# Kernel optimization log

Measured on AMD Instinct MI355X. Metric: run time of the kernel, lower is better.

## Reference

```python
"""Hybrid bidirectional encoder trunk: DEPTH residual layers, each a single pre-RMSNorm mixer sub-layer with three parallel token-mixer branches fed by one combined input projection.

Branches: (A) bidirectional HGRN2 gated linear recurrence with state expansion in chunkwise form, (B) chunked gMLP spatial-gating unit over 128-position chunks, (C) +-128 windowed grouped-query attention with QK-norm, rotary and per-head sink logits in banded blocks.
Each branch output is multiplied by its own SiLU gate path, projected to D_MODEL, merged with per-channel sigmoid gates computed from the normalised input, and passed through one output projection.

Inputs: x (BATCH, SEQ, D_MODEL) float32 plus per-layer parameters stacked on a leading DEPTH axis.
Output: (BATCH, SEQ, D_MODEL).
"""
import jax, jax.numpy as jnp
from jax import lax
import numpy as np

D_MODEL = 1024
BATCH = 4
SEQ = 8192
DEPTH = 4

HG_HEADS = 4
HG_DK = 128
HG_DV = 128
HG_CHUNK = 64
HG_QK = HG_HEADS * HG_DK
HG_W = HG_HEADS * HG_DV
SG_GROUPS = 4
SG_CHUNK = 128
SG_W = 512
SG_GW = SG_W // SG_GROUPS
AT_QHEADS = 8
AT_KVHEADS = 2
AT_HD = 64
AT_WINDOW = 128
AT_BLOCK = 128
AT_W = AT_QHEADS * AT_HD
AT_KVW = AT_KVHEADS * AT_HD
ROPE_THETA = 10000.0
N_BRANCH = 3
EPS = 1e-6
N_IN = 3 * HG_QK + 2 * HG_W + 3 * SG_W + 2 * AT_W + 2 * AT_KVW + N_BRANCH * D_MODEL


def _split_sizes():
    return [HG_QK, HG_QK, HG_QK, HG_W, HG_W, SG_W, SG_W, SG_W,
            AT_W, AT_KVW, AT_KVW, AT_W, D_MODEL, D_MODEL, D_MODEL]


def rms_norm(x, g):
    xf = x.astype(jnp.float32)
    y = xf * lax.rsqrt(jnp.mean(xf * xf, axis=-1, keepdims=True) + EPS)
    return (y * g.astype(jnp.float32)).astype(x.dtype)


def layer_norm(x, g, b):
    xf = x.astype(jnp.float32)
    mu = jnp.mean(xf, axis=-1, keepdims=True)
    var = jnp.mean(jnp.square(xf - mu), axis=-1, keepdims=True)
    y = (xf - mu) * lax.rsqrt(var + EPS) * g.astype(jnp.float32) + b.astype(jnp.float32)
    return y.astype(x.dtype)


def rope_tables(L):
    half = AT_HD // 2
    inv_freq = ROPE_THETA ** (-jnp.arange(half, dtype=jnp.float32) / half)
    ang = jnp.arange(L, dtype=jnp.float32)[:, None] * inv_freq[None, :]
    return jnp.cos(ang)[None, :, None, :], jnp.sin(ang)[None, :, None, :]


def apply_rope(x, cos, sin):
    x1, x2 = jnp.split(x.astype(jnp.float32), 2, axis=-1)
    y = jnp.concatenate([x1 * cos - x2 * sin, x2 * cos + x1 * sin], axis=-1)
    return y.astype(x.dtype)


def hgrn2_gates(a, lb):
    a = a.astype(jnp.float32)
    log_f = jnp.logaddexp(jnp.log(lb), jnp.log1p(-lb) + jax.nn.log_sigmoid(a))
    k = (1.0 - lb) * jax.nn.sigmoid(-a)
    return log_f, k


def hgrn2_bidirectional(q, a_fwd, a_bwd, i, lb):
    B, L, _ = q.shape
    H, C = HG_HEADS, HG_CHUNK
    n_chunks = L // C
    lf_f, k_f = hgrn2_gates(a_fwd, lb[0])
    lf_b, k_b = hgrn2_gates(a_bwd, lb[1])

    def heads(t, d):
        return t.astype(jnp.float32).reshape(B, L, H, d)

    qh, vh = heads(q, HG_DK), heads(i, HG_DV)
    q2 = jnp.concatenate([qh, qh[:, ::-1]], axis=2)
    v2 = jnp.concatenate([vh, vh[:, ::-1]], axis=2)
    k2 = jnp.concatenate([heads(k_f, HG_DK), heads(k_b, HG_DK)[:, ::-1]], axis=2)
    lf2 = jnp.concatenate([heads(lf_f, HG_DK), heads(lf_b, HG_DK)[:, ::-1]], axis=2)

    def to_chunks(t):
        return t.reshape(B, n_chunks, C, 2 * H, t.shape[-1]).transpose(1, 0, 3, 2, 4)

    tri = jnp.tril(jnp.ones((C, C), dtype=bool))

    def step(S, xs):
        qc, kc, vc, lfc = xs
        b = jnp.cumsum(lfc, axis=2)
        diff = b[:, :, :, None, :] - b[:, :, None, :, :]
        decay = jnp.exp(jnp.where(tri[None, None, :, :, None], diff, -jnp.inf))
        scores = jnp.einsum('bhtd,bhtsd,bhsd->bhts', qc, decay, kc)
        o = jnp.einsum('bhts,bhsv->bhtv', scores, vc) + jnp.einsum('bhtd,bhdv->bhtv', qc * jnp.exp(b), S)
        b_end = b[:, :, -1, :]
        S_new = jnp.exp(b_end)[..., None] * S + jnp.einsum(
            'bhsd,bhsv->bhdv', kc * jnp.exp(b_end[:, :, None, :] - b), vc)
        return S_new, o

    S0 = jnp.zeros((B, 2 * H, HG_DK, HG_DV), jnp.float32)
    _, o = lax.scan(step, S0, (to_chunks(q2), to_chunks(k2), to_chunks(v2), to_chunks(lf2)))
    o = o.transpose(1, 0, 3, 2, 4).reshape(B, L, 2 * H, HG_DV)
    return o[:, :, :H] + o[:, ::-1, H:]


def spatial_gating(u, v, ln_g, ln_b, w_s, b_s):
    B, L, _ = u.shape
    vn = layer_norm(v, ln_g, ln_b).reshape(B, L // SG_CHUNK, SG_CHUNK, SG_GROUPS, SG_GW)
    mixed = jnp.einsum('gts,bnsgc->bntgc', w_s, vn) + b_s.T[None, None, :, :, None]
    return u * mixed.reshape(B, L, SG_W)


def window_attention(q, k, v, sink):
    B, L, _, _ = q.shape
    nb = L // AT_BLOCK
    G = AT_QHEADS // AT_KVHEADS
    qb = q.reshape(B, nb, AT_BLOCK, AT_KVHEADS, G, AT_HD)
    pad = ((0, 0), (AT_BLOCK, AT_BLOCK), (0, 0), (0, 0))

    def band(t):
        tp = jnp.pad(t, pad).reshape(B, nb + 2, AT_BLOCK, AT_KVHEADS, AT_HD)
        return jnp.concatenate([tp[:, :-2], tp[:, 1:-1], tp[:, 2:]], axis=2)

    kw, vw = band(k), band(v)
    blk = jnp.arange(nb)[:, None] * AT_BLOCK
    qpos = blk + jnp.arange(AT_BLOCK)[None, :]
    kpos = blk - AT_BLOCK + jnp.arange(3 * AT_BLOCK)[None, :]
    rel = kpos[:, None, :] - qpos[:, :, None]
    mask = (jnp.abs(rel) <= AT_WINDOW) & ((kpos >= 0) & (kpos < L))[:, None, :]
    s = jnp.einsum('bnqhgd,bnkhd->bnhgqk', qb, kw).astype(jnp.float32) * (AT_HD ** -0.5)
    s = jnp.where(mask[None, :, None, None], s, -jnp.inf)
    sk = sink.astype(jnp.float32).reshape(AT_KVHEADS, G)[None, None, :, :, None, None]
    m = jnp.maximum(jnp.max(s, axis=-1, keepdims=True), sk)
    p = jnp.exp(s - m)
    w = p / (jnp.sum(p, axis=-1, keepdims=True) + jnp.exp(sk - m))
    o = jnp.einsum('bnhgqk,bnkhd->bnqhgd', w.astype(v.dtype), vw)
    return o.reshape(B, L, AT_W)


def setup_inputs(seed: int = 0) -> dict:
    key = jax.random.key(seed)
    ks = jax.random.split(key, 16)
    f32 = jnp.float32
    nrm = lambda k, shape, scale: jax.random.normal(k, shape, f32) * scale
    return {
        'x': jax.random.normal(ks[0], (BATCH, SEQ, D_MODEL), f32),
        'w_in': nrm(ks[1], (DEPTH, D_MODEL, N_IN), D_MODEL ** -0.5),
        'norm_gain': 1.0 + nrm(ks[2], (DEPTH, D_MODEL), 0.02),
        'lb_logits': nrm(ks[3], (DEPTH, 2 * HG_QK), 1.0),
        'hg_norm_gain': 1.0 + nrm(ks[4], (DEPTH, HG_HEADS, HG_DV), 0.02),
        'sg_ln_gain': 1.0 + nrm(ks[5], (DEPTH, SG_W), 0.02),
        'sg_ln_bias': nrm(ks[6], (DEPTH, SG_W), 0.02),
        'w_spatial': nrm(ks[7], (DEPTH, SG_GROUPS, SG_CHUNK, SG_CHUNK), SG_CHUNK ** -0.5),
        'b_spatial': 1.0 + nrm(ks[8], (DEPTH, SG_GROUPS, SG_CHUNK), 0.02),
        'q_norm_gain': 1.0 + nrm(ks[9], (DEPTH, AT_HD), 0.02),
        'k_norm_gain': 1.0 + nrm(ks[10], (DEPTH, AT_HD), 0.02),
        'sink_logits': nrm(ks[11], (DEPTH, AT_QHEADS), 0.5),
        'w_branch_a': nrm(ks[12], (DEPTH, HG_W, D_MODEL), HG_W ** -0.5),
        'w_branch_b': nrm(ks[13], (DEPTH, SG_W, D_MODEL), SG_W ** -0.5),
        'w_branch_c': nrm(ks[14], (DEPTH, AT_W, D_MODEL), AT_W ** -0.5),
        'w_out': nrm(ks[15], (DEPTH, D_MODEL, D_MODEL), D_MODEL ** -0.5),
    }


def reference(x, w_in, norm_gain, lb_logits, hg_norm_gain, sg_ln_gain, sg_ln_bias, w_spatial, b_spatial,
              q_norm_gain, k_norm_gain, sink_logits, w_branch_a, w_branch_b, w_branch_c, w_out):
    B, L, _ = x.shape
    cos, sin = rope_tables(L)
    split_at = np.cumsum(_split_sizes())[:-1].tolist()
    p_lb = jax.nn.softmax(lb_logits.astype(jnp.float32), axis=0)
    lower = jnp.maximum(jnp.cumsum(p_lb, axis=0) - p_lb[0:1], 0.0).reshape(DEPTH, 2, HG_QK)

    for l in range(DEPTH):
        h = rms_norm(x, norm_gain[l])
        proj = jnp.einsum('bld,dn->bln', h, w_in[l])
        (qa, fa_f, fa_b, ia, za, ub, vb, zb, qc, kc, vc, zc,
         g_a, g_b, g_c) = jnp.split(proj, split_at, axis=-1)

        ya = hgrn2_bidirectional(qa, fa_f, fa_b, ia, lower[l]).astype(x.dtype)
        ya = rms_norm(ya, hg_norm_gain[l]).reshape(B, L, HG_W) * jax.nn.silu(za)

        yb = spatial_gating(jax.nn.gelu(ub), jax.nn.gelu(vb), sg_ln_gain[l], sg_ln_bias[l],
                            w_spatial[l], b_spatial[l]) * jax.nn.silu(zb)

        qh = apply_rope(rms_norm(qc.reshape(B, L, AT_QHEADS, AT_HD), q_norm_gain[l]), cos, sin)
        kh = apply_rope(rms_norm(kc.reshape(B, L, AT_KVHEADS, AT_HD), k_norm_gain[l]), cos, sin)
        vh = vc.reshape(B, L, AT_KVHEADS, AT_HD)
        yc = window_attention(qh, kh, vh, sink_logits[l]) * jax.nn.silu(zc)

        merged = (jax.nn.sigmoid(g_a) * jnp.einsum('blw,wd->bld', ya, w_branch_a[l])
                  + jax.nn.sigmoid(g_b) * jnp.einsum('blw,wd->bld', yb, w_branch_b[l])
                  + jax.nn.sigmoid(g_c) * jnp.einsum('blw,wd->bld', yc, w_branch_c[l]))
        x = x + jnp.einsum('bld,de->ble', merged, w_out[l])
    return x
```

## Files before the change

kernel.hip:

```cpp
#include <hip/hip_runtime.h>
#include <hip/hip_cooperative_groups.h>
#include <cstdio>
namespace cg = cooperative_groups;

#define LAS __attribute__((address_space(3)))
#define DI __device__ __forceinline__
typedef unsigned short bf16_t;
typedef short bf16x8 __attribute__((ext_vector_type(8)));
typedef short bf16x4 __attribute__((ext_vector_type(4)));
typedef float f32x4 __attribute__((ext_vector_type(4)));
typedef float f32x2 __attribute__((ext_vector_type(2)));
typedef unsigned u32x4 __attribute__((ext_vector_type(4)));
typedef unsigned u32x2 __attribute__((ext_vector_type(2)));
typedef __bf16 bfv2 __attribute__((ext_vector_type(2)));

constexpr int T_TOK = 32768, SEQ = 8192, DM = 1024, DEPTH = 4;
constexpr int NP = 5376;
constexpr int NIN = 8448;
constexpr float EPS = 1e-6f;
constexpr int C_QA = 0, C_IA = 512, C_LFF = 1024, C_LFB = 1536, C_ZA = 2048, C_UB = 2560, C_ZB = 3072, C_VB = 3584,
              C_QC = 4096, C_ZC = 4608, C_KC = 5120, C_VC = 5248;
constexpr int C_MERGED = 1024;
constexpr int C_GSCR = 3072;

// ... 214 lines not shown
            for (int j = 0; j < 8; ++j) { const float f = lbv[j] + (1.0f - lbv[j]) * fsigmoid(v[j]); hh[j] = f2h(fmaxf(__builtin_amdgcn_logf(f), -43.0f)); }
            w.x = hh[0] | ((unsigned)hh[1] << 16); w.y = hh[2] | ((unsigned)hh[3] << 16); w.z = hh[4] | ((unsigned)hh[5] << 16); w.w = hh[6] | ((unsigned)hh[7] << 16);
          } else {
            if (act == 1) {
#pragma unroll
              for (int j = 0; j < 8; ++j) v[j] = fsilu(v[j]);
            } else if (act == 2) {
#pragma unroll
              for (int j = 0; j < 8; ++j) v[j] = fgelu(v[j]);
            }
            w.x = pk_bf16(v[0], v[1]); w.y = pk_bf16(v[2], v[3]); w.z = pk_bf16(v[4], v[5]); w.w = pk_bf16(v[6], v[7]);
          }
          *(u32x4*)(P + (size_t)(row0 + ai * HALF + m * 16) * NP + col0) = w;
          asm volatile("" ::: "memory");
        }
    }
  }
};
struct EpiMerge {
  bf16_t* P; const float* ssq; unsigned char* scr;
  template <int MODE>
  DI void run(const f32x4 (&acc)[2][2][4][2], const GUnit& u, int wr, int wc, int fr, int fq, const LAS unsigned char* lds) const {
    const int row0 = u.pm * BM + wr * 64 + fr;
    unsigned voff = (unsigned)((wr * 4 + wc) * 64 + fq * 16 + fr) * 8u; asm volatile("" : "+v"(voff));
#pragma unroll
    for (int ai = 0; ai < 2; ++ai) {
      u32x2 g[4][2]; u32x4 mm[4][2];
      if (MODE >= 1) {
#pragma unroll
        for (int m = 0; m < 4; ++m)
#pragma unroll
          for (int bj = 0; bj < 2; ++bj) { const int q = (ai * 4 + m) * 2 + bj;
            g[m][bj] = *(const u32x2*)((scr + 131072 + q * 4096) + voff);
            if (MODE >= 2) mm[m][bj] = *(const u32x4*)((scr + q * 8192) + voff * 2u); }
      }
#pragma unroll
      for (int m = 0; m < 4; ++m) {
        const int r = row0 + ai * HALF + m * 16;
        float rsv = 0.f; if (MODE == 0) rsv = row_rs_lds(lds, wr * 64 + fr + ai * HALF + m * 16, fq) * -1.4426950408889634f;
#pragma unroll
        for (int bj = 0; bj < 2; ++bj) {
          const int q = (ai * 4 + m) * 2 + bj;
          u32x2* gp = (u32x2*)((scr + 131072 + q * 4096) + voff); u32x4* mp = (u32x4*)((scr + q * 8192) + voff * 2u);
          if (MODE == 0) {
            u32x2 w = {0u, 0u};
#pragma unroll
            for (int j = 0; j < 4; ++j) {
              w.x |= (unsigned)__float2uint_rn(__builtin_amdgcn_rcpf(__builtin_fmaf(__builtin_amdgcn_exp2f(acc[ai][bj][m][0][j] * rsv), 1.0f / 255.0f, 1.0f / 255.0f))) << (8 * j);
              w.y |= (unsigned)__float2uint_rn(__builtin_amdgcn_rcpf(__builtin_fmaf(__builtin_amdgcn_exp2f(acc[ai][bj][m][1][j] * rsv), 1.0f / 255.0f, 1.0f / 255.0f))) << (8 * j); }
            *gp = w;
          } else {
            const u32x2 gg = g[m][bj];
            float v[8];
#pragma unroll
            for (int j = 0; j < 4; ++j) { v[j] = acc[ai][bj][m][0][j] * ((float)((gg.x >> (8 * j)) & 0xffu) * (1.0f / 255.0f)); v[4 + j] = acc[ai][bj][m][1][j] * ((float)((gg.y >> (8 * j)) & 0xffu) * (1.0f / 255.0f)); }
            if (MODE >= 2) { const u32x4 mv = mm[m][bj];
              v[0] += bflo(mv.x); v[1] += bfhi(mv.x); v[2] += bflo(mv.y); v[3] += bfhi(mv.y); v[4] += bflo(mv.z); v[5] += bfhi(mv.z); v[6] += bflo(mv.w); v[7] += bfhi(mv.w); }
            u32x4 w; w.x = pk_bf16(v[0], v[1]); w.y = pk_bf16(v[2], v[3]); w.z = pk_bf16(v[4], v[5]); w.w = pk_bf16(v[6], v[7]);
            if (MODE == 3) *(u32x4*)(P + (size_t)r * NP + C_MERGED + u.pn * BM + bj * HALF + wc * 32 + 8 * fq) = w;
            else *mp = w;
          }
        }
      }
      asm volatile("" ::: "memory");
    }
  }
  DI void operator()(const f32x4 (&acc)[2][2][4][2], const GUnit& u, int wr, int wc, int fr, int fq, const LAS unsigned char* lds) const {
    if (u.mode == 0) run<0>(acc, u, wr, wc, fr, fq, lds); else if (u.mode == 1) run<1>(acc, u, wr, wc, fr, fq, lds); else if (u.mode == 2) run<2>(acc, u, wr, wc, fr, fq, lds); else run<3>(acc, u, wr, wc, fr, fq, lds);
  }
};
struct EpiOut {
  const float* XI; float* XO; bf16_t* XB; float* ssqn; int first, lastl;
  DI void operator()(const f32x4 (&acc)[2][2][4][2], const GUnit& u, int wr, int wc, int fr, int fq, const LAS unsigned char*) const {
    const int row0 = u.pm * BM + wr * 64 + fr;
#pragma unroll
    for (int ai = 0; ai < 2; ++ai)
#pragma unroll
      for (int mh = 0; mh < 2; ++mh) {
        f32x4 xa[2][2], xb2[2][2];
        if (first) {
#pragma unroll
          for (int mm = 0; mm < 2; ++mm)
#pragma unroll
            for (int bj = 0; bj < 2; ++bj) { const float* xi = XI + (size_t)(row0 + ai * HALF + (mh * 2 + mm) * 16) * DM + u.pn * BM + bj * HALF + wc * 32 + 8 * fq; xa[mm][bj] = *(const f32x4*)xi; xb2[mm][bj] = *(const f32x4*)(xi + 4); }
        } else {
          u32x4 xw[2][2];
#pragma unroll
          for (int mm = 0; mm < 2; ++mm)
#pragma unroll
            for (int bj = 0; bj < 2; ++bj) xw[mm][bj] = *(const u32x4*)(XB + (size_t)(row0 + ai * HALF + (mh * 2 + mm) * 16) * DM + u.pn * BM + bj * HALF + wc * 32 + 8 * fq);
#pragma unroll
          for (int mm = 0; mm < 2; ++mm)
#pragma unroll
            for (int bj = 0; bj < 2; ++bj) { xa[mm][bj] = (f32x4){bflo(xw[mm][bj].x), bfhi(xw[mm][bj].x), bflo(xw[mm][bj].y), bfhi(xw[mm][bj].y)}; xb2[mm][bj] = (f32x4){bflo(xw[mm][bj].z), bfhi(xw[mm][bj].z), bflo(xw[mm][bj].w), bfhi(xw[mm][bj].w)}; }
        }
#pragma unroll
        for (int mm = 0; mm < 2; ++mm) {
          const int m = mh * 2 + mm;
          const int r = row0 + ai * HALF + m * 16; float ss = 0.f;
#pragma unroll
          for (int bj = 0; bj < 2; ++bj) {
            const int col0 = u.pn * BM + bj * HALF + wc * 32 + 8 * fq;
            f32x4 x0 = xa[mm][bj] + acc[ai][bj][m][0], x1 = xb2[mm][bj] + acc[ai][bj][m][1];
            if (lastl) { float* xp = XO + (size_t)r * DM + col0; *(f32x4*)xp = x0; *(f32x4*)(xp + 4) = x1; }
            else {
              u32x4 w; w.x = pk_bf16(x0[0], x0[1]); w.y = pk_bf16(x0[2], x0[3]); w.z = pk_bf16(x1[0], x1[1]); w.w = pk_bf16(x1[2], x1[3]);
              *(u32x4*)(XB + (size_t)r * DM + col0) = w;
              ss += (x0[0] * x0[0] + x0[1] * x0[1]) + (x0[2] * x0[2] + x0[3] * x0[3]) + (x1[0] * x1[0] + x1[1] * x1[1]) + (x1[2] * x1[2] + x1[3] * x1[3]);
            }
          }
          if (!lastl) { ss += __shfl_xor(ss, 16); ss += __shfl_xor(ss, 32);
            if (fq == 0) ssqn[(size_t)r * 16 + u.pn * 4 + wc] = ss; }
        }
        asm volatile("" ::: "memory");
      }
  }
};

DI int inproj_orig_col(int n) {
  const int mb = n >> 7, w = n & 127; int ob;
  if (mb < 4) ob = mb; else if (mb < 8) ob = mb + 8; else if (mb < 16) ob = mb - 4; else if (mb < 24) ob = mb;
  else if (mb < 28) ob = mb + 4; else if (mb < 32) ob = mb - 4; else if (mb < 36) ob = mb; else if (mb < 40) ob = mb + 2; else ob = mb - 4;
  return ob * 128 + w;
}
DI void convert_w(const float* W, int ldw, int K, bf16_t* Wt, int Nn, int mapmode, int colbase, const float* gain, long gtid, long gthreads) {
  const long ntask = (long)Nn * (K / 8);
  for (long task0 = gtid; task0 < ntask; task0 += 2 * gthreads) {
    float v[2][8]; int k8s[2], ns[2]; bool ok[2];
#pragma unroll
    for (int u = 0; u < 2; ++u) {
      const long task = task0 + u * gthreads; ok[u] = task < ntask; const long tk = ok[u] ? task : task0;
      const int k8 = (int)(tk / Nn), n = (int)(tk - (long)k8 * Nn); k8s[u] = k8; ns[u] = n;
      const int oc = mapmode ? inproj_orig_col(n) : colbase + n;
#pragma unroll
      for (int i = 0; i < 8; ++i) v[u][i] = W[(size_t)(k8 * 8 + i) * ldw + oc];
    }
#pragma unroll
    for (int u = 0; u < 2; ++u) {
      const int k8 = k8s[u], n = ns[u];
      if (gain) { const f32x4 g0 = *(const f32x4*)(gain + k8 * 8), g1 = *(const f32x4*)(gain + k8 * 8 + 4);
#pragma unroll
        for (int i = 0; i < 4; ++i) { v[u][i] *= g0[i]; v[u][4 + i] *= g1[i]; } }
      u32x4 w; w.x = pk_bf16(v[u][0], v[u][1]); w.y = pk_bf16(v[u][2], v[u][3]); w.z = pk_bf16(v[u][4], v[u][5]); w.w = pk_bf16(v[u][6], v[u][7]);
      if (ok[u]) *(u32x4*)(Wt + (size_t)n * K + k8 * 8) = w;
    }
  }
}

typedef short s16x4 __attribute__((ext_vector_type(4)));
DI bf16x8 tr_pair(const LAS bf16_t* p0, const LAS bf16_t* p1) {
  const s16x4 a = __builtin_amdgcn_ds_read_tr16_b64_v4i16((LAS s16x4*)p0), b = __builtin_amdgcn_ds_read_tr16_b64_v4i16((LAS s16x4*)p1);
  return (bf16x8){a[0], a[1], a[2], a[3], b[0], b[1], b[2], b[3]};
}
constexpr int SG_LD = 272;
DI void sgu_item(LAS unsigned char* lds, const Params& p, int l, int item) {
  bf16_t* P = (bf16_t*)(p.ws + WS_PROJ);
  const int tid = opaque_tid(), wid = __builtin_amdgcn_readfirstlane(tid >> 6), lane = tid & 63, fr = lane & 15, fq = lane >> 4;
  const size_t tok0 = (size_t)item * 128;
  LAS float* stat = (LAS float*)lds;
  LAS bf16_t* vn = (LAS bf16_t*)(lds + 1024);
  LAS float* lng = (LAS float*)(lds + 1024 + 128 * SG_LD * 2); LAS float* lnb = lng + 512;
  __syncthreads();
  lng[tid] = p.sg_g[l * 512 + tid]; lnb[tid] = p.sg_b[l * 512 + tid];
  {
    u32x4 w[16];
#pragma unroll
    for (int i = 0; i < 16; ++i) w[i] = *(const u32x4*)(P + (tok0 + wid * 16 + i) * NP + C_VB + lane * 8);
#pragma unroll
    for (int i = 0; i < 16; ++i) {
      const float v[8] = {fgelu(bflo(w[i].x)), fgelu(bfhi(w[i].x)), fgelu(bflo(w[i].y)), fgelu(bfhi(w[i].y)), fgelu(bflo(w[i].z)), fgelu(bfhi(w[i].z)), fgelu(bflo(w[i].w)), fgelu(bfhi(w[i].w))};
      float sm = 0.f;
#pragma unroll
      for (int j = 0; j < 8; ++j) sm += v[j];
#pragma unroll
      for (int o = 32; o >= 1; o >>= 1) sm += __shfl_xor(sm, o);
      const float mu = sm * (1.0f / 512.0f); float q = 0.f;
#pragma unroll
      for (int j = 0; j < 8; ++j) { const float d = v[j] - mu; q += d * d; }
#pragma unroll
      for (int o = 32; o >= 1; o >>= 1) q += __shfl_xor(q, o);
      if (lane == 0) { stat[(wid * 16 + i) * 2] = mu; stat[(wid * 16 + i) * 2 + 1] = rsqrtf(q * (1.0f / 512.0f) + EPS); }
    }
  }
  __syncthreads();
  const int s_row = tid >> 2, cq = tid & 3;
  const float mu = stat[s_row * 2], rstd = stat[s_row * 2 + 1];
  for (int hf = 0; hf < 2; ++hf) {
    {
      u32x4 w[8];
#pragma unroll
      for (int o = 0; o < 8; ++o) w[o] = *(const u32x4*)(P + (tok0 + s_row) * NP + C_VB + hf * 256 + cq * 64 + o * 8);
#pragma unroll
      for (int o = 0; o < 8; ++o) {
        const int c0 = hf * 256 + cq * 64 + o * 8;
        const f32x4 g0 = *(const LAS f32x4*)(lng + c0), g1 = *(const LAS f32x4*)(lng + c0 + 4), b0 = *(const LAS f32x4*)(lnb + c0), b1 = *(const LAS f32x4*)(lnb + c0 + 4);
        u32x4 r;
        r.x = pk_bf16((fgelu(bflo(w[o].x)) - mu) * rstd * g0[0] + b0[0], (fgelu(bfhi(w[o].x)) - mu) * rstd * g0[1] + b0[1]);
        r.y = pk_bf16((fgelu(bflo(w[o].y)) - mu) * rstd * g0[2] + b0[2], (fgelu(bfhi(w[o].y)) - mu) * rstd * g0[3] + b0[3]);
        r.z = pk_bf16((fgelu(bflo(w[o].z)) - mu) * rstd * g1[0] + b1[0], (fgelu(bfhi(w[o].z)) - mu) * rstd * g1[1] + b1[1]);
        r.w = pk_bf16((fgelu(bflo(w[o].w)) - mu) * rstd * g1[2] + b1[2], (fgelu(bfhi(w[o].w)) - mu) * rstd * g1[3] + b1[3]);
        *(LAS u32x4*)(vn + s_row * SG_LD + cq * 64 + o * 8) = r;
      }
    }
    __syncthreads();
    const int t = wid * 16 + fr;
#pragma unroll
    for (int gg = 0; gg < 2; ++gg) {
      const int g = hf * 2 + gg;
      const float* wrow = p.w_sp + (((size_t)l * 4 + g) * 128 + t) * 128;
      bf16x8 bfrag[4];
      f32x4 wa[4], wb[4];
#pragma unroll
      for (int kk = 0; kk < 4; ++kk) { wa[kk] = *(const f32x4*)(wrow + kk * 32 + fq * 4); wb[kk] = *(const f32x4*)(wrow + kk * 32 + 16 + fq * 4); }
      const float bias = p.b_sp[((size_t)l * 4 + g) * 128 + t];
      u32x2 uu[8], zz[8];
#pragma unroll
      for (int ct = 0; ct < 8; ++ct) { const size_t off = (tok0 + t) * NP + g * 128 + ct * 16 + fq * 4; uu[ct] = *(const u32x2*)(P + off + C_UB); zz[ct] = *(const u32x2*)(P + off + C_ZB); }
      asm volatile("" ::: "memory");
#pragma unroll
      for (int kk = 0; kk < 4; ++kk) { u32x4 w; w.x = pk_bf16(wa[kk][0], wa[kk][1]); w.y = pk_bf16(wa[kk][2], wa[kk][3]); w.z = pk_bf16(wb[kk][0], wb[kk][1]); w.w = pk_bf16(wb[kk][2], wb[kk][3]); bfrag[kk] = __builtin_bit_cast(bf16x8, w); }
#pragma unroll
      for (int ct = 0; ct < 8; ++ct) {
        f32x4 acc = {0.f, 0.f, 0.f, 0.f};
#pragma unroll
        for (int kk = 0; kk < 4; ++kk) {
          const LAS bf16_t* base = vn + (kk * 32 + fq * 4 + (fr >> 2)) * SG_LD + gg * 128 + ct * 16 + (fr & 3) * 4;
          const bf16x8 a = tr_pair(base, base + 16 * SG_LD);
          acc = mfma16(a, bfrag[kk], acc);
        }
        const size_t off = (tok0 + t) * NP + g * 128 + ct * 16 + fq * 4;
        const float o0 = fgelu(bflo(uu[ct].x)) * (acc[0] + bias) * fsilu(bflo(zz[ct].x)), o1 = fgelu(bfhi(uu[ct].x)) * (acc[1] + bias) * fsilu(bfhi(zz[ct].x));
        const float o2 = fgelu(bflo(uu[ct].y)) * (acc[2] + bias) * fsilu(bflo(zz[ct].y)), o3 = fgelu(bfhi(uu[ct].y)) * (acc[3] + bias) * fsilu(bfhi(zz[ct].y));
        u32x2 w; w.x = pk_bf16(o0, o1); w.y = pk_bf16(o2, o3);
        *(u32x2*)(P + off + C_UB) = w;
      }
    }
    __syncthreads();
  }
}

constexpr int AT_KLD = 80;
constexpr int AT_VLD = 80;
DI void rope8(const float (&x1)[8], const float (&x2)[8], float rstd, const float* g1, const float* g2, const float* cs, u32x4& o0, u32x4& o1) {
  const f32x4 c0 = *(const f32x4*)cs, c1 = *(const f32x4*)(cs + 4), s0 = *(const f32x4*)(cs + 32), s1 = *(const f32x4*)(cs + 36);
  const f32x4 ga0 = *(const f32x4*)g1, ga1 = *(const f32x4*)(g1 + 4), gb0 = *(const f32x4*)g2, gb1 = *(const f32x4*)(g2 + 4);
  float y1[8], y2[8];
#pragma unroll
  for (int j = 0; j < 8; ++j) {
    const float c = j < 4 ? c0[j & 3] : c1[j & 3], sn = j < 4 ? s0[j & 3] : s1[j & 3];
    const float a = x1[j] * rstd * (j < 4 ? ga0[j & 3] : ga1[j & 3]), bb = x2[j] * rstd * (j < 4 ? gb0[j & 3] : gb1[j & 3]);
    y1[j] = a * c - bb * sn; y2[j] = bb * c + a * sn;
  }
  o0.x = pk_bf16(y1[0], y1[1]); o0.y = pk_bf16(y1[2], y1[3]); o0.z = pk_bf16(y1[4], y1[5]); o0.w = pk_bf16(y1[6], y1[7]);
  o1.x = pk_bf16(y2[0], y2[1]); o1.y = pk_bf16(y2[2], y2[3]); o1.z = pk_bf16(y2[4], y2[5]); o1.w = pk_bf16(y2[6], y2[7]);
}
DI void attn_item(LAS unsigned char* lds, const Params& p, int l, int item) {
  bf16_t* P = (bf16_t*)(p.ws + WS_PROJ);
  const float* ropec = (const float*)(p.ws + WS_ROPE);
  const int tid = opaque_tid(), wid = __builtin_amdgcn_readfirstlane(tid >> 6), lane = tid & 63, fr = lane & 15, fq = lane >> 4;
  const int blk = item & 63, kvh = (item >> 6) & 1, b = item >> 7;
  const size_t tokb = (size_t)b * SEQ;
  LAS bf16_t* Ks = (LAS bf16_t*)lds;
  LAS bf16_t* Vs = (LAS bf16_t*)(lds + 384 * AT_KLD * 2);
  const float* qg = p.qg + l * 64; const float* kg = p.kg + l * 64;
  __syncthreads();
  {
    u32x4 w[6];
#pragma unroll
    for (int it = 0; it < 6; ++it) { const int task = it * 512 + tid; const int kk = task >> 3, o8 = task & 7; const int pos = blk * 128 - 128 + kk;
      const int pc = pos < 0 ? 0 : (pos >= SEQ ? SEQ - 1 : pos);
      w[it] = *(const u32x4*)(P + (tokb + pc) * NP + C_VC + kvh * 64 + o8 * 8); }
#pragma unroll
    for (int it = 0; it < 6; ++it) { const int task = it * 512 + tid; const int kk = task >> 3, o8 = task & 7; *(LAS u32x4*)(Vs + kk * AT_VLD + o8 * 8) = w[it]; }
  }
  {
    u32x4 w0[3], w1[3];
#pragma unroll
    for (int it = 0; it < 3; ++it) { const int task = it * 512 + tid; const int kk = task >> 2, o = task & 3; const int pos = blk * 128 - 128 + kk;
      const int pc = pos < 0 ? 0 : (pos >= SEQ ? SEQ - 1 : pos);
      const bf16_t* src = P + (tokb + pc) * NP + C_KC + kvh * 64 + o * 8; w0[it] = *(const u32x4*)src; w1[it] = *(const u32x4*)(src + 32); }
#pragma unroll
    for (int it = 0; it < 3; ++it) { const int task = it * 512 + tid; const int kk = task >> 2, o = task & 3; const int pos = blk * 128 - 128 + kk;
      const float x1[8] = {bflo(w0[it].x), bfhi(w0[it].x), bflo(w0[it].y), bfhi(w0[it].y), bflo(w0[it].z), bfhi(w0[it].z), bflo(w0[it].w), bfhi(w0[it].w)};
      const float x2[8] = {bflo(w1[it].x), bfhi(w1[it].x), bflo(w1[it].y), bfhi(w1[it].y), bflo(w1[it].z), bfhi(w1[it].z), bflo(w1[it].w), bfhi(w1[it].w)};
      float ss = 0.f;
#pragma unroll
      for (int j = 0; j < 8; ++j) ss += x1[j] * x1[j] + x2[j] * x2[j];
      ss += __shfl_xor(ss, 1); ss += __shfl_xor(ss, 2);
      const float rstd = rsqrtf(ss * (1.0f / 64.0f) + EPS);
      const int pc = pos < 0 ? 0 : (pos >= SEQ ? SEQ - 1 : pos);
      u32x4 o0, o1; rope8(x1, x2, rstd, kg + o * 8, kg + 32 + o * 8, ropec + (size_t)pc * 64 + o * 8, o0, o1);
      *(LAS u32x4*)(Ks + kk * AT_KLD + o * 8) = o0; *(LAS u32x4*)(Ks + kk * AT_KLD + 32 + o * 8) = o1; }
  }
  float gq = fabsf(qg[lane]), gk = fabsf(kg[lane]);
#pragma unroll
  for (int o = 32; o >= 1; o >>= 1) { gq = fmaxf(gq, __shfl_xor(gq, o)); gk = fmaxf(gk, __shfl_xor(gk, o)); }
  const int hq = kvh * 4 + (wid & 3), half = wid >> 2;
  const float sinkv = p.sink[l * 8 + hq];
  const float mshift = fmaxf(8.0f * gq * gk, sinkv) * 1.4426950408889634f;
  bf16x8 qf[4][2];
  {
    u32x4 w0[4], w1[4];
#pragma unroll
    for (int qt = 0; qt < 4; ++qt) { const int pos = blk * 128 + half * 64 + qt * 16 + fr; const bf16_t* src = P + (tokb + pos) * NP + C_QC + hq * 64 + fq * 8; w0[qt] = *(const u32x4*)src; w1[qt] = *(const u32x4*)(src + 32); }
#pragma unroll
    for (int qt = 0; qt < 4; ++qt) {
      const int pos = blk * 128 + half * 64 + qt * 16 + fr;
      const float x1[8] = {bflo(w0[qt].x), bfhi(w0[qt].x), bflo(w0[qt].y), bfhi(w0[qt].y), bflo(w0[qt].z), bfhi(w0[qt].z), bflo(w0[qt].w), bfhi(w0[qt].w)};
      const float x2[8] = {bflo(w1[qt].x), bfhi(w1[qt].x), bflo(w1[qt].y), bfhi(w1[qt].y), bflo(w1[qt].z), bfhi(w1[qt].z), bflo(w1[qt].w), bfhi(w1[qt].w)};
      float ss = 0.f;
#pragma unroll
      for (int j = 0; j < 8; ++j) ss += x1[j] * x1[j] + x2[j] * x2[j];
      ss += __shfl_xor(ss, 16); ss += __shfl_xor(ss, 32);
      const float rstd = rsqrtf(ss * (1.0f / 64.0f) + EPS) * (0.125f * 1.4426950408889634f);
      u32x4 o0, o1; rope8(x1, x2, rstd, qg + fq * 8, qg + 32 + fq * 8, ropec + (size_t)pos * 64 + fq * 8, o0, o1);
      qf[qt][0] = __builtin_bit_cast(bf16x8, o0); qf[qt][1] = __builtin_bit_cast(bf16x8, o1);
    }
  }
  __syncthreads();
  f32x4 oacc[4][4];
  float lsum[4] = {0.f, 0.f, 0.f, 0.f};
#pragma unroll
  for (int a = 0; a < 4; ++a)
#pragma unroll
    for (int c = 0; c < 4; ++c) oacc[a][c] = (f32x4){0.f, 0.f, 0.f, 0.f};
  const int qs = half * 64;
  for (int kp = 0; kp < 12; ++kp) {
    const int k0 = kp * 32 - 128;
    if (k0 + 31 < qs - 128 || k0 > qs + 63 + 128) continue;
    const int kabs0 = blk * 128 + k0;
    if (kabs0 + 31 < 0 || kabs0 >= SEQ) continue;
    bf16x8 kf[2][2];
#pragma unroll
    for (int kt = 0; kt < 2; ++kt)
#pragma unroll
      for (int hh = 0; hh < 2; ++hh) kf[kt][hh] = *(const LAS bf16x8*)(Ks + (kp * 32 + kt * 16 + fr) * AT_KLD + hh * 32 + fq * 8);
    bf16x8 vf[4];
#pragma unroll
    for (int dt = 0; dt < 4; ++dt) { const LAS bf16_t* base = Vs + (kp * 32 + fq * 4 + (fr >> 2)) * AT_VLD + dt * 16 + (fr & 3) * 4; vf[dt] = tr_pair(base, base + 16 * AT_VLD); }
#pragma unroll
    for (int qt = 0; qt < 4; ++qt) {
      const int q0 = qs + qt * 16;
      const bool interior = (k0 + 31 - q0 <= 128) && (q0 + 15 - k0 <= 128) && (kabs0 >= 0) && (kabs0 + 31 < SEQ);
      const int qrel = q0 + fr;
      float pv[8];
#pragma unroll
      for (int kt = 0; kt < 2; ++kt) {
        f32x4 sc = {-mshift, -mshift, -mshift, -mshift};
        sc = mfma16(kf[kt][0], qf[qt][0], sc); sc = mfma16(kf[kt][1], qf[qt][1], sc);
        if (interior) {
#pragma unroll
          for (int j = 0; j < 4; ++j) { const float e = __builtin_amdgcn_exp2f(sc[j]); pv[kt * 4 + j] = e; lsum[qt] += e; }
        } else {
#pragma unroll
          for (int j = 0; j < 4; ++j) {
            const int krel = k0 + kt * 16 + fq * 4 + j; const int kab = blk * 128 + krel; const int d = krel - qrel;
            const bool ok = (d <= 128) && (d >= -128) && (kab >= 0) && (kab < SEQ);
            const float e = ok ? __builtin_amdgcn_exp2f(sc[j]) : 0.f;
            pv[kt * 4 + j] = e; lsum[qt] += e;
          }
        }
      }
      u32x4 pw; pw.x = pk_bf16(pv[0], pv[1]); pw.y = pk_bf16(pv[2], pv[3]); pw.z = pk_bf16(pv[4], pv[5]); pw.w = pk_bf16(pv[6], pv[7]);
      const bf16x8 pb = __builtin_bit_cast(bf16x8, pw);
#pragma unroll
      for (int dt = 0; dt < 4; ++dt) oacc[dt][qt] = mfma16(vf[dt], pb, oacc[dt][qt]);
    }
  }
  const float esink = __builtin_amdgcn_exp2f(sinkv * 1.4426950408889634f - mshift);
  u32x2 zz[4][4];
#pragma unroll
  for (int qt = 0; qt < 4; ++qt)
#pragma unroll
    for (int dt = 0; dt < 4; ++dt) { const int pos = blk * 128 + half * 64 + qt * 16 + fr; zz[qt][dt] = *(const u32x2*)(P + (tokb + pos) * NP + hq * 64 + dt * 16 + fq * 4 + C_ZC); }
#pragma unroll
  for (int qt = 0; qt < 4; ++qt) {
    float ls = lsum[qt]; ls += __shfl_xor(ls, 16); ls += __shfl_xor(ls, 32);
    const float inv = 1.0f / (ls + esink);
    const int pos = blk * 128 + half * 64 + qt * 16 + fr;
#pragma unroll
    for (int dt = 0; dt < 4; ++dt) {
      const size_t off = (tokb + pos) * NP + hq * 64 + dt * 16 + fq * 4;
      const u32x2 z = zz[qt][dt];
      u32x2 w; w.x = pk_bf16(oacc[dt][qt][0] * inv * fsilu(bflo(z.x)), oacc[dt][qt][1] * inv * fsilu(bfhi(z.x))); w.y = pk_bf16(oacc[dt][qt][2] * inv * fsilu(bflo(z.y)), oacc[dt][qt][3] * inv * fsilu(bfhi(z.y)));
      *(u32x2*)(P + off + C_QC) = w;
    }
  }
}

constexpr int SCR = 512, NSC = SEQ / SCR, NSUB = SCR / 64;
constexpr int H_QLD = 144, H_TLD = 80;
// ... 377 lines not shown
```

Before: 4.943 ms.

## Single-pass SGU LayerNorm into full-width LDS tile, removing second V read

The spatial-gating item now computes GELU plus LayerNorm statistics and writes the normalized bf16 V tile directly into a full 512-wide LDS buffer in one pass. The earlier version re-read V from global memory and recomputed GELU in two half-width passes. The gain and bias now come straight from global memory instead of being staged in LDS, and the four group matmuls run in a rolled loop with fewer barriers. In exchange the LDS footprint roughly doubles (stride 528), which may lower occupancy or collide with the LDS budget of the other branches.

```diff
diff --git a/kernel.hip b/kernel.hip
--- a/kernel.hip
+++ b/kernel.hip
@@ -390,23 +390,22 @@
   const s16x4 a = __builtin_amdgcn_ds_read_tr16_b64_v4i16((LAS s16x4*)p0), b = __builtin_amdgcn_ds_read_tr16_b64_v4i16((LAS s16x4*)p1);
   return (bf16x8){a[0], a[1], a[2], a[3], b[0], b[1], b[2], b[3]};
 }
-constexpr int SG_LD = 272;
+constexpr int SG_LD = 528;
 DI void sgu_item(LAS unsigned char* lds, const Params& p, int l, int item) {
   bf16_t* P = (bf16_t*)(p.ws + WS_PROJ);
   const int tid = opaque_tid(), wid = __builtin_amdgcn_readfirstlane(tid >> 6), lane = tid & 63, fr = lane & 15, fq = lane >> 4;
   const size_t tok0 = (size_t)item * 128;
-  LAS float* stat = (LAS float*)lds;
-  LAS bf16_t* vn = (LAS bf16_t*)(lds + 1024);
-  LAS float* lng = (LAS float*)(lds + 1024 + 128 * SG_LD * 2); LAS float* lnb = lng + 512;
+  LAS bf16_t* vn = (LAS bf16_t*)lds;
   __syncthreads();
-  lng[tid] = p.sg_g[l * 512 + tid]; lnb[tid] = p.sg_b[l * 512 + tid];
   {
+    const float* lng = p.sg_g + l * 512 + lane * 8; const float* lnb = p.sg_b + l * 512 + lane * 8;
+    const f32x4 g0 = *(const f32x4*)lng, g1 = *(const f32x4*)(lng + 4), b0 = *(const f32x4*)lnb, b1 = *(const f32x4*)(lnb + 4);
     u32x4 w[16];
 #pragma unroll
     for (int i = 0; i < 16; ++i) w[i] = *(const u32x4*)(P + (tok0 + wid * 16 + i) * NP + C_VB + lane * 8);
 #pragma unroll
     for (int i = 0; i < 16; ++i) {
-      const float v[8] = {fgelu(bflo(w[i].x)), fgelu(bfhi(w[i].x)), fgelu(bflo(w[i].y)), fgelu(bfhi(w[i].y)), fgelu(bflo(w[i].z)), fgelu(bfhi(w[i].z)), fgelu(bflo(w[i].w)), fgelu(bfhi(w[i].w))};
+      float v[8] = {fgelu(bflo(w[i].x)), fgelu(bfhi(w[i].x)), fgelu(bflo(w[i].y)), fgelu(bfhi(w[i].y)), fgelu(bflo(w[i].z)), fgelu(bfhi(w[i].z)), fgelu(bflo(w[i].w)), fgelu(bfhi(w[i].w))};
       float sm = 0.f;
 #pragma unroll
       for (int j = 0; j < 8; ++j) sm += v[j];
@@ -414,67 +413,49 @@
       for (int o = 32; o >= 1; o >>= 1) sm += __shfl_xor(sm, o);
       const float mu = sm * (1.0f / 512.0f); float q = 0.f;
 #pragma unroll
-      for (int j = 0; j < 8; ++j) { const float d = v[j] - mu; q += d * d; }
+      for (int j = 0; j < 8; ++j) { v[j] -= mu; q += v[j] * v[j]; }
 #pragma unroll
       for (int o = 32; o >= 1; o >>= 1) q += __shfl_xor(q, o);
-      if (lane == 0) { stat[(wid * 16 + i) * 2] = mu; stat[(wid * 16 + i) * 2 + 1] = rsqrtf(q * (1.0f / 512.0f) + EPS); }
+      const float rstd = rsqrtf(q * (1.0f / 512.0f) + EPS);
+      u32x4 r;
+      r.x = pk_bf16(v[0] * rstd * g0[0] + b0[0], v[1] * rstd * g0[1] + b0[1]); r.y = pk_bf16(v[2] * rstd * g0[2] + b0[2], v[3] * rstd * g0[3] + b0[3]);
+      r.z = pk_bf16(v[4] * rstd * g1[0] + b1[0], v[5] * rstd * g1[1] + b1[1]); r.w = pk_bf16(v[6] * rstd * g1[2] + b1[2], v[7] * rstd * g1[3] + b1[3]);
+      *(LAS u32x4*)(vn + (wid * 16 + i) * SG_LD + lane * 8) = r;
     }
   }
   __syncthreads();
-  const int s_row = tid >> 2, cq = tid & 3;
-  const float mu = stat[s_row * 2], rstd = stat[s_row * 2 + 1];
-  for (int hf = 0; hf < 2; ++hf) {
-    {
-      u32x4 w[8];
-#pragma unroll
-      for (int o = 0; o < 8; ++o) w[o] = *(const u32x4*)(P + (tok0 + s_row) * NP + C_VB + hf * 256 + cq * 64 + o * 8);
-#pragma unroll
-      for (int o = 0; o < 8; ++o) {
-        const int c0 = hf * 256 + cq * 64 + o * 8;
-        const f32x4 g0 = *(const LAS f32x4*)(lng + c0), g1 = *(const LAS f32x4*)(lng + c0 + 4), b0 = *(const LAS f32x4*)(lnb + c0), b1 = *(const LAS f32x4*)(lnb + c0 + 4);
-        u32x4 r;
-        r.x = pk_bf16((fgelu(bflo(w[o].x)) - mu) * rstd * g0[0] + b0[0], (fgelu(bfhi(w[o].x)) - mu) * rstd * g0[1] + b0[1]);
-        r.y = pk_bf16((fgelu(bflo(w[o].y)) - mu) * rstd * g0[2] + b0[2], (fgelu(bfhi(w[o].y)) - mu) * rstd * g0[3] + b0[3]);
-        r.z = pk_bf16((fgelu(bflo(w[o].z)) - mu) * rstd * g1[0] + b1[0], (fgelu(bfhi(w[o].z)) - mu) * rstd * g1[1] + b1[1]);
-        r.w = pk_bf16((fgelu(bflo(w[o].w)) - mu) * rstd * g1[2] + b1[2], (fgelu(bfhi(w[o].w)) - mu) * rstd * g1[3] + b1[3]);
-        *(LAS u32x4*)(vn + s_row * SG_LD + cq * 64 + o * 8) = r;
-      }
-    }
-    __syncthreads();
-    const int t = wid * 16 + fr;
-#pragma unroll
-    for (int gg = 0; gg < 2; ++gg) {
-      const int g = hf * 2 + gg;
-      const float* wrow = p.w_sp + (((size_t)l * 4 + g) * 128 + t) * 128;
-      bf16x8 bfrag[4];
-      f32x4 wa[4], wb[4];
-#pragma unroll
-      for (int kk = 0; kk < 4; ++kk) { wa[kk] = *(const f32x4*)(wrow + kk * 32 + fq * 4); wb[kk] = *(const f32x4*)(wrow + kk * 32 + 16 + fq * 4); }
-      const float bias = p.b_sp[((size_t)l * 4 + g) * 128 + t];
-      u32x2 uu[8], zz[8];
-#pragma unroll
-      for (int ct = 0; ct < 8; ++ct) { const size_t off = (tok0 + t) * NP + g * 128 + ct * 16 + fq * 4; uu[ct] = *(const u32x2*)(P + off + C_UB); zz[ct] = *(const u32x2*)(P + off + C_ZB); }
-      asm volatile("" ::: "memory");
-#pragma unroll
-      for (int kk = 0; kk < 4; ++kk) { u32x4 w; w.x = pk_bf16(wa[kk][0], wa[kk][1]); w.y = pk_bf16(wa[kk][2], wa[kk][3]); w.z = pk_bf16(wb[kk][0], wb[kk][1]); w.w = pk_bf16(wb[kk][2], wb[kk][3]); bfrag[kk] = __builtin_bit_cast(bf16x8, w); }
-#pragma unroll
-      for (int ct = 0; ct < 8; ++ct) {
-        f32x4 acc = {0.f, 0.f, 0.f, 0.f};
-#pragma unroll
-        for (int kk = 0; kk < 4; ++kk) {
-          const LAS bf16_t* base = vn + (kk * 32 + fq * 4 + (fr >> 2)) * SG_LD + gg * 128 + ct * 16 + (fr & 3) * 4;
-          const bf16x8 a = tr_pair(base, base + 16 * SG_LD);
-          acc = mfma16(a, bfrag[kk], acc);
-        }
-        const size_t off = (tok0 + t) * NP + g * 128 + ct * 16 + fq * 4;
-        const float o0 = fgelu(bflo(uu[ct].x)) * (acc[0] + bias) * fsilu(bflo(zz[ct].x)), o1 = fgelu(bfhi(uu[ct].x)) * (acc[1] + bias) * fsilu(bfhi(zz[ct].x));
-        const float o2 = fgelu(bflo(uu[ct].y)) * (acc[2] + bias) * fsilu(bflo(zz[ct].y)), o3 = fgelu(bfhi(uu[ct].y)) * (acc[3] + bias) * fsilu(bfhi(zz[ct].y));
-        u32x2 w; w.x = pk_bf16(o0, o1); w.y = pk_bf16(o2, o3);
-        *(u32x2*)(P + off + C_UB) = w;
-      }
-    }
-    __syncthreads();
-  }
+  const int t = wid * 16 + fr;
+#pragma unroll 1
+  for (int g = 0; g < 4; ++g) {
+    const float* wrow = p.w_sp + (((size_t)l * 4 + g) * 128 + t) * 128;
+    bf16x8 bfrag[4];
+    f32x4 wa[4], wb[4];
+#pragma unroll
+    for (int kk = 0; kk < 4; ++kk) { wa[kk] = *(const f32x4*)(wrow + kk * 32 + fq * 4); wb[kk] = *(const f32x4*)(wrow + kk * 32 + 16 + fq * 4); }
+    const float bias = p.b_sp[((size_t)l * 4 + g) * 128 + t];
+    u32x2 uu[8], zz[8];
+#pragma unroll
+    for (int ct = 0; ct < 8; ++ct) { const size_t off = (tok0 + t) * NP + g * 128 + ct * 16 + fq * 4; uu[ct] = *(const u32x2*)(P + off + C_UB); zz[ct] = *(const u32x2*)(P + off + C_ZB); }
+    asm volatile("" ::: "memory");
+#pragma unroll
+    for (int kk = 0; kk < 4; ++kk) { u32x4 w; w.x = pk_bf16(wa[kk][0], wa[kk][1]); w.y = pk_bf16(wa[kk][2], wa[kk][3]); w.z = pk_bf16(wb[kk][0], wb[kk][1]); w.w = pk_bf16(wb[kk][2], wb[kk][3]); bfrag[kk] = __builtin_bit_cast(bf16x8, w); }
+#pragma unroll
+    for (int ct = 0; ct < 8; ++ct) {
+      f32x4 acc = {0.f, 0.f, 0.f, 0.f};
+#pragma unroll
+      for (int kk = 0; kk < 4; ++kk) {
+        const LAS bf16_t* base = vn + (kk * 32 + fq * 4 + (fr >> 2)) * SG_LD + g * 128 + ct * 16 + (fr & 3) * 4;
+        const bf16x8 a = tr_pair(base, base + 16 * SG_LD);
+        acc = mfma16(a, bfrag[kk], acc);
+      }
+      const size_t off = (tok0 + t) * NP + g * 128 + ct * 16 + fq * 4;
+      const float o0 = fgelu(bflo(uu[ct].x)) * (acc[0] + bias) * fsilu(bflo(zz[ct].x)), o1 = fgelu(bfhi(uu[ct].x)) * (acc[1] + bias) * fsilu(bfhi(zz[ct].x));
+      const float o2 = fgelu(bflo(uu[ct].y)) * (acc[2] + bias) * fsilu(bflo(zz[ct].y)), o3 = fgelu(bfhi(uu[ct].y)) * (acc[3] + bias) * fsilu(bfhi(zz[ct].y));
+      u32x2 w; w.x = pk_bf16(o0, o1); w.y = pk_bf16(o2, o3);
+      *(u32x2*)(P + off + C_UB) = w;
+    }
+  }
+  __syncthreads();
 }
 
 constexpr int AT_KLD = 80;
```

Measured after the change: 4.878 ms (median of 2 runs). No clear change (-1.3%).
